# Performance work log

Measured on AMD Instinct MI355X. Metric: run time of the kernel, lower is better.

The kernel has to match this reference:

```python
"""Hybrid decoder trunk: 4 interleaved layers alternating two causal token mixers.

Layer i uses mixer (i mod 2): even layers = widened short gated convolution mixer (LFM2 style),
odd layers = widened dilated sliding-window attention (LongNet mixture of dilations) with QK-norm
and a T5 relative-position bias table shared by all attention layers. Each layer is a single
pre-RMSNorm residual sub-layer whose branch carries a Mamba-style SiLU gate path.

Inputs:  x (BATCH, SEQ, D_MODEL) float32 plus per-layer weights (see setup_inputs).
Output:  (BATCH, SEQ, D_MODEL) residual stream after DEPTH layers.
"""
import math
import jax, jax.numpy as jnp
from jax import lax

D_MODEL = 1024
BATCH = 4
SEQ = 4096
DEPTH = 4

N_MIXERS = 2
CONV_EXPAND = 2
CONV_WIDTH = D_MODEL * CONV_EXPAND
CONV_K = 3
HEAD_DIM = 64
HEADS_PER_GROUP = D_MODEL // HEAD_DIM
DILATED_GROUPS = ((128, 1), (512, 4), (2048, 16))
N_GROUPS = len(DILATED_GROUPS)
ATTN_WIDTH = HEADS_PER_GROUP * HEAD_DIM
QKV_COLS = N_GROUPS * 3 * ATTN_WIDTH
BLOCK = 128
N_BUCKETS = 32
MAX_DISTANCE = 2048
EPS = 1e-6
N_CONV_LAYERS = (DEPTH + 1) // 2
N_ATTN_LAYERS = DEPTH // 2


def rms_norm(x, g):
    xf = x.astype(jnp.float32)
    y = xf * lax.rsqrt(jnp.mean(xf * xf, axis=-1, keepdims=True) + EPS)
    return (y * g.astype(jnp.float32)).astype(x.dtype)


def t5_bucket(dist):
    """Causal T5 bucket of a non-negative token distance (int32)."""
    max_exact = N_BUCKETS // 2
    d = jnp.maximum(dist, 1).astype(jnp.float32)
    large = max_exact + (jnp.log(d / max_exact) / math.log(MAX_DISTANCE / max_exact)
                         * (N_BUCKETS - max_exact)).astype(jnp.int32)
    large = jnp.minimum(large, N_BUCKETS - 1)
    return jnp.where(dist < max_exact, dist, large)


def short_conv_mixer(h, w_in, w_conv, w_out):
    """y = W_out( silu(z) * B * conv3(C * u) ), causal depthwise width-3 conv.
    h: (B,S,D); w_in: (D, 4*E); w_conv: (K, E); w_out: (E, D)."""
    S = h.shape[1]
    proj = h @ w_in
    b_gate, c_gate, u, z = jnp.split(proj, 4, axis=-1)
    v = c_gate * u
    vp = jnp.pad(v, ((0, 0), (CONV_K - 1, 0), (0, 0)))
    conv = sum(w_conv[k] * vp[:, k:k + S] for k in range(CONV_K))
    y = b_gate * conv * jax.nn.silu(z)
    return y @ w_out


def dilated_group_attention(q, k, v, bias_tab, window, dilation):
    """Causal dilated sliding-window attention for one head group.
    Query t attends to keys t - dilation*j, j = 0..window/dilation, gathered by stride:
    the sequence is split into `dilation` residue classes, each a dense sub-sequence on which
    the pattern is a causal local window, evaluated with banded 128-query blocks.
    q,k,v: (B,S,H,Dh); bias_tab: (N_BUCKETS, H).
    Returns out (B,S,H,Dh) and log softmax denominator lse (B,S,H) in float32."""
    B, S, H, Dh = q.shape
    L = S // dilation
    nb = -(-L // BLOCK)
    Lp = nb * BLOCK
    span = window // dilation

    def to_sub(t):
        t = t.reshape(B, L, dilation, H, Dh).transpose(0, 2, 3, 1, 4)
        t = jnp.pad(t, ((0, 0), (0, 0), (0, 0), (0, Lp - L), (0, 0)))
        return t.reshape(B, dilation, H, nb, BLOCK, Dh)

    def band(t):
        prev = jnp.pad(t, ((0, 0), (0, 0), (0, 0), (1, 0), (0, 0), (0, 0)))[:, :, :, :-1]
        return jnp.concatenate([prev, t], axis=4)

    qs = to_sub(q)
    kb = band(to_sub(k))
    vb = band(to_sub(v))
    logits = jnp.einsum('brhnqd,brhnkd->brhnqk', qs, kb).astype(jnp.float32) * (HEAD_DIM ** -0.5)

    a = jnp.arange(BLOCK)[:, None]
    kk = jnp.arange(2 * BLOCK)[None, :]
    step = BLOCK + a - kk
    blk = jnp.arange(nb)[:, None, None]
    key_pos = (blk - 1) * BLOCK + kk[None]
    valid = (step >= 0) & (step <= span) & (key_pos >= 0)
    bucket = t5_bucket(jnp.clip(step, 0, span) * dilation)
    bias = bias_tab.astype(jnp.float32)[bucket].transpose(2, 0, 1)[:, None]

    logits = jnp.where(valid, logits + bias, -jnp.inf)
    lse = jax.nn.logsumexp(logits, axis=-1)
    probs = jnp.exp(logits - lse[..., None])
    out = jnp.einsum('brhnqk,brhnkd->brhnqd', probs.astype(v.dtype), vb)

    out = out.reshape(B, dilation, H, Lp, Dh)[:, :, :, :L]
    out = out.transpose(0, 3, 1, 2, 4).reshape(B, S, H, Dh)
    lse = lse.reshape(B, dilation, H, Lp)[:, :, :, :L]
    lse = lse.transpose(0, 3, 1, 2).reshape(B, S, H)
    return out, lse


def dilated_attention_mixer(h, w_in, q_gain, k_gain, w_out, rel_bias):
    """Single combined projection -> 3 dilation groups (q,k,v each) + SiLU gate path.
    Group outputs of the same head slot are merged weighted by their softmax denominators.
    h: (B,S,D); w_in: (D, QKV_COLS + ATTN_WIDTH); q_gain/k_gain: (G, Dh);
    w_out: (ATTN_WIDTH, D); rel_bias: (N_BUCKETS, G*H)."""
    B, S, _ = h.shape
    proj = h @ w_in
    qkv = proj[..., :QKV_COLS].reshape(B, S, N_GROUPS, 3, HEADS_PER_GROUP, HEAD_DIM)
    z = proj[..., QKV_COLS:]
    outs, lses = [], []
    for g, (window, dilation) in enumerate(DILATED_GROUPS):
        q = rms_norm(qkv[:, :, g, 0], q_gain[g])
        k = rms_norm(qkv[:, :, g, 1], k_gain[g])
        bias_g = rel_bias[:, g * HEADS_PER_GROUP:(g + 1) * HEADS_PER_GROUP]
        o, l = dilated_group_attention(q, k, qkv[:, :, g, 2], bias_g, window, dilation)
        outs.append(o)
        lses.append(l)
    alpha = jax.nn.softmax(jnp.stack(lses, axis=0), axis=0)
    o = jnp.sum(alpha[..., None] * jnp.stack(outs, axis=0).astype(jnp.float32), axis=0)
    y = o.reshape(B, S, ATTN_WIDTH).astype(h.dtype) * jax.nn.silu(z)
    return y @ w_out


def setup_inputs(seed: int = 0) -> dict:
    key = jax.random.key(seed)
    ks = jax.random.split(key, 12)
    f32 = jnp.float32
    nc, na = N_CONV_LAYERS, N_ATTN_LAYERS
    x = jax.random.normal(ks[0], (BATCH, SEQ, D_MODEL), f32)
    conv_norm = 1.0 + 0.1 * jax.random.normal(ks[1], (nc, D_MODEL), f32)
    conv_w_in = jax.random.normal(ks[2], (nc, D_MODEL, 4 * CONV_WIDTH), f32) * D_MODEL ** -0.5
    conv_w = jax.random.normal(ks[3], (nc, CONV_K, CONV_WIDTH), f32) * CONV_K ** -0.5
    conv_w_out = jax.random.normal(ks[4], (nc, CONV_WIDTH, D_MODEL), f32) * CONV_WIDTH ** -0.5
    attn_norm = 1.0 + 0.1 * jax.random.normal(ks[5], (na, D_MODEL), f32)
    attn_w_in = jax.random.normal(ks[6], (na, D_MODEL, QKV_COLS + ATTN_WIDTH), f32) * D_MODEL ** -0.5
    attn_q_gain = 1.0 + 0.1 * jax.random.normal(ks[7], (na, N_GROUPS, HEAD_DIM), f32)
    attn_k_gain = 1.0 + 0.1 * jax.random.normal(ks[8], (na, N_GROUPS, HEAD_DIM), f32)
    attn_w_out = jax.random.normal(ks[9], (na, ATTN_WIDTH, D_MODEL), f32) * ATTN_WIDTH ** -0.5
    rel_bias = 0.5 * jax.random.normal(ks[10], (N_BUCKETS, N_GROUPS * HEADS_PER_GROUP), f32)
    return {"x": x, "conv_norm": conv_norm, "conv_w_in": conv_w_in, "conv_w": conv_w,
            "conv_w_out": conv_w_out, "attn_norm": attn_norm, "attn_w_in": attn_w_in,
            "attn_q_gain": attn_q_gain, "attn_k_gain": attn_k_gain, "attn_w_out": attn_w_out,
            "rel_bias": rel_bias}


def reference(x, conv_norm, conv_w_in, conv_w, conv_w_out, attn_norm, attn_w_in,
              attn_q_gain, attn_k_gain, attn_w_out, rel_bias):
    for i in range(DEPTH):
        j = i // N_MIXERS
        if i % N_MIXERS == 0:
            h = rms_norm(x, conv_norm[j])
            x = x + short_conv_mixer(h, conv_w_in[j], conv_w[j], conv_w_out[j])
        else:
            h = rms_norm(x, attn_norm[j])
            x = x + dilated_attention_mixer(h, attn_w_in[j], attn_q_gain[j], attn_k_gain[j],
                                            attn_w_out[j], rel_bias)
    return x
```

## Files before the change

### kernel.hip

```cpp
#include <hip/hip_runtime.h>
#include <cstdio>
#include <cstdint>
#include <cmath>
#define MK_PER_PHASE 0
#define OPT_C1 1
#define OPT_RES 1
#define OPT_A1 1
#define OPT_A3 1
#define OPT_A2 1
namespace pg8 {
#define PG8_LAS __attribute__((address_space(3)))
typedef unsigned short bf16_t;
typedef short bf16x8 __attribute__((ext_vector_type(8)));
typedef float f32x4 __attribute__((ext_vector_type(4)));
typedef unsigned u32x4 __attribute__((ext_vector_type(4)));
constexpr int BM = 256, BK = 64, HALF = 128, HTB = HALF * BK * 2  , STAGE_BYTES = 8 * HTB, NXCD = 8, WGM = 8;

__host__ __device__ __forceinline__ int lds_byte(int r, int c) { const int st = (r >> 4) * 2 + (c >> 5), rr = r & 15, cc = c & 31, ob = rr * 64 + cc * 2; return st * 1024 + (ob ^ (((ob >> 9) & 1) << 5)); }
__host__ __device__ __forceinline__ void stage_rc(int b, int& R, int& C) { const int st = b / 1024, sb = b % 1024, swz = sb ^ (((sb >> 9) & 1) << 5); R = (st >> 1) * 16 + swz / 64; C = (st & 1) * 32 + (swz % 64) / 2; }
__host__ __device__ __forceinline__ int perm32(int rho) { const int n = rho >> 4, i = rho & 15; return 8 * (i >> 2) + 4 * n + (i & 3); }

struct Unit { int pm, pn; };
struct Gemm { const bf16_t* A; const bf16_t* Bt; int M, N, K; };

// ... 330 lines not shown
                for (int n = 0; n < 2; ++n) {
                    *(f32x4*)(xout + off + bj * 128 + n * 16) = xn[bj][n];
                    v2u w; w.x = pk2(xn[bj][n][0], xn[bj][n][1]); w.y = pk2(xn[bj][n][2], xn[bj][n][3]);
                    *(v2u*)(xb + off + bj * 128 + n * 16) = w;
                }
            ss += __shfl_xor(ss, 16); ss += __shfl_xor(ss, 32);
            if (fq == 0) ssq[(size_t)(u.pm * 256 + ai * 128 + wr * 64 + m * 16 + fr) * 16 + u.pn * 4 + wc] = ss;
        }
    }
};
struct QKV {
    static constexpr bool PERM = true, AFTER_DRAIN = false, DUP = (DUP_EPI != 0);
    const float* ssq; bf16_t* Q; bf16_t* K; bf16_t* Vv; const float* qg; const float* kg;
    __device__ __forceinline__ void operator()(const f32x4 (&acc)[2][2][4][2], const Unit& u, int wr, int wc, int fr, int fq) const {
        const int which = u.pn >> 2, h = (u.pn & 3) * 4 + wc;
        bf16_t* base = Q + (ptrdiff_t)(which == 1) * (K - Q) + (ptrdiff_t)(which == 2) * (Vv - Q);
        const float* gp = qg + (ptrdiff_t)(which == 1) * (kg - qg); const float gsc = which == 0 ? QSCALE : 1.0f; const bool nrm = which < 2;
        const f32x4 g00 = *(const f32x4*)(gp + 8 * fq), g01 = *(const f32x4*)(gp + 8 * fq + 4), g10 = *(const f32x4*)(gp + 32 + 8 * fq), g11 = *(const f32x4*)(gp + 32 + 8 * fq + 4);
        float rsv[2][4]; rows_rs(ssq, u.pm * 256 + wr * 64 + fr, fq, rsv);
#pragma unroll
        for (int ai = 0; ai < 2; ++ai)
#pragma unroll
            for (int m = 0; m < 4; ++m) {
                const int row = u.pm * 256 + ai * 128 + wr * 64 + m * 16 + fr;
                const float rs = rsv[ai][m];
                f32x4 v[2][2]; float ss = 0.f;
#pragma unroll
                for (int bj = 0; bj < 2; ++bj)
#pragma unroll
                    for (int n = 0; n < 2; ++n) { v[bj][n] = acc[ai][bj][m][n] * rs; const f32x4 t = v[bj][n]; ss += (t[0] * t[0] + t[1] * t[1]) + (t[2] * t[2] + t[3] * t[3]); }
                ss += __shfl_xor(ss, 16); ss += __shfl_xor(ss, 32);
                const float rn = gsc * __builtin_amdgcn_rsqf(ss * (1.0f / HD) + EPS);
#pragma unroll
                for (int bj = 0; bj < 2; ++bj) {
                    f32x4 a = v[bj][0], b = v[bj][1];
                    if (nrm) { a = a * (bj == 0 ? g00 : g10) * rn; b = b * (bj == 0 ? g01 : g11) * rn; }
                    v4u w; w.x = pk2(a[0], a[1]); w.y = pk2(a[2], a[3]); w.z = pk2(b[0], b[1]); w.w = pk2(b[2], b[3]);
                    *(v4u*)(base + (size_t)row * DM + h * HD + 32 * bj + 8 * fq) = w;
                }
            }
    }
};
struct ZMerge {
    static constexpr bool PERM = true, AFTER_DRAIN = false, DUP = false;
    const float* ssq; const bf16_t* O0; const bf16_t* O1; const bf16_t* O2; const float* lse; bf16_t* Y;
    struct RowIn { v4u a[2], b[2], c[2]; f32x4 sq; float l0, l1, l2; };
    __device__ __forceinline__ void load_row(RowIn& r, int row, int h, int fq) const {
        const size_t off = (size_t)row * DM + h * HD + 8 * fq;
        r.sq = *(const f32x4*)(ssq + (size_t)row * 16 + 4 * fq);
        r.l0 = lse[((size_t)0 * MROWS + row) * 16 + h]; r.l1 = lse[((size_t)1 * MROWS + row) * 16 + h]; r.l2 = lse[((size_t)2 * MROWS + row) * 16 + h];
#pragma unroll
        for (int bj = 0; bj < 2; ++bj) { r.a[bj] = *(const v4u*)(O0 + off + 32 * bj); r.b[bj] = *(const v4u*)(O1 + off + 32 * bj); r.c[bj] = *(const v4u*)(O2 + off + 32 * bj); }
    }
    __device__ __forceinline__ void operator()(const f32x4 (&acc)[2][2][4][2], const Unit& u, int wr, int wc, int fr, int fq) const {
        const int h = u.pn * 4 + wc, row0 = u.pm * 256 + wr * 64 + fr;
        RowIn in[2];
        load_row(in[0], row0, h, fq);
#pragma unroll
        for (int i = 0; i < 8; ++i) {
            const int ai = i >> 2, m = i & 3, row = row0 + ai * 128 + m * 16;
            if (i + 1 < 8) load_row(in[(i + 1) & 1], row0 + ((i + 1) >> 2) * 128 + ((i + 1) & 3) * 16, h, fq);
            const RowIn& r = in[i & 1];
            float tq = (r.sq[0] + r.sq[1]) + (r.sq[2] + r.sq[3]); tq += __shfl_xor(tq, 16); tq += __shfl_xor(tq, 32);
            const float rs = __builtin_amdgcn_rsqf(tq * (1.0f / DM) + EPS);
            const float mx = fmaxf(r.l0, fmaxf(r.l1, r.l2));
            float w0 = __builtin_amdgcn_exp2f(r.l0 - mx), w1 = __builtin_amdgcn_exp2f(r.l1 - mx), w2 = __builtin_amdgcn_exp2f(r.l2 - mx);
            const float inv = __builtin_amdgcn_rcpf(w0 + w1 + w2); w0 *= inv; w1 *= inv; w2 *= inv;
#pragma unroll
            for (int bj = 0; bj < 2; ++bj) {
                const v4u a = r.a[bj], b = r.b[bj], c = r.c[bj];
                float o[8];
#pragma unroll
                for (int k = 0; k < 4; ++k) { o[2 * k] = w0 * bflo(a[k]) + w1 * bflo(b[k]) + w2 * bflo(c[k]); o[2 * k + 1] = w0 * bfhi(a[k]) + w1 * bfhi(b[k]) + w2 * bfhi(c[k]); }
                const f32x4 z0 = acc[ai][bj][m][0] * rs, z1 = acc[ai][bj][m][1] * rs;
                float y[8];
#pragma unroll
                for (int k = 0; k < 4; ++k) { y[k] = o[k] * z0[k] * sigmoidf_(z0[k]); y[4 + k] = o[4 + k] * z1[k] * sigmoidf_(z1[k]); }
                v4u w; w.x = pk2(y[0], y[1]); w.y = pk2(y[2], y[3]); w.z = pk2(y[4], y[5]); w.w = pk2(y[6], y[7]);
                *(v4u*)(Y + (size_t)row * DM + h * HD + 32 * bj + 8 * fq) = w;
            }
        }
    }
};
}

namespace naive {
template <class AL, class BL, class EP>
__device__ __forceinline__ void gemm_tile(LAS float* sm, int K, int row0, const AL& al, const BL& bl, const EP& ep) {
    const int tid = threadIdx.x, tx = tid & 15, ty = tid >> 4;
    LAS float* sA = sm; LAS float* sB = sm + 16 * 132;
    float acc[4][4];
#pragma unroll
    for (int i = 0; i < 4; ++i)
#pragma unroll
        for (int j = 0; j < 4; ++j) acc[i][j] = 0.f;
    for (int k0 = 0; k0 < K; k0 += 16) {
#pragma unroll
        for (int i = 0; i < 4; ++i) { const int idx = tid + 512 * i, r = idx >> 4, kk = idx & 15; sA[kk * 132 + r] = al(row0 + r, k0 + kk); }
#pragma unroll
        for (int i = 0; i < 2; ++i) { const int idx = tid + 512 * i, kk = idx >> 6, c = idx & 63; sB[kk * 68 + c] = bl(k0 + kk, c); }
        __syncthreads();
#pragma unroll
        for (int kk = 0; kk < 16; ++kk) {
            float a[4], b[4];
#pragma unroll
            for (int i = 0; i < 4; ++i) a[i] = sA[kk * 132 + ty * 4 + i];
#pragma unroll
            for (int j = 0; j < 4; ++j) b[j] = sB[kk * 68 + tx + 16 * j];
#pragma unroll
            for (int i = 0; i < 4; ++i)
#pragma unroll
                for (int j = 0; j < 4; ++j) acc[i][j] = fmaf(a[i], b[j], acc[i][j]);
        }
        __syncthreads();
    }
#pragma unroll
    for (int i = 0; i < 4; ++i) ep(row0 + ty * 4 + i, tx, acc[i][0], acc[i][1], acc[i][2], acc[i][3]);
}
struct ALbf { const bf16* A; int ld; __device__ __forceinline__ float operator()(int r, int k) const { return bf2f(A[(size_t)r * ld + k]); } };
__device__ __forceinline__ float red16(float v) { v += __shfl_xor(v, 1); v += __shfl_xor(v, 2); v += __shfl_xor(v, 4); v += __shfl_xor(v, 8); return v; }

struct BLc1 { const float* w; const float* nrm; int ct; __device__ __forceinline__ float operator()(int k, int c) const { return w[(size_t)k * CN + (c >> 4) * CE + ct * 16 + (c & 15)] * nrm[k]; } };
struct EPc1 { const float* ssq; bf16* V; bf16* G; int ct;
    __device__ __forceinline__ void operator()(int row, int tx, float a0, float a1, float a2, float a3) const {
        const float rs = row_rs(ssq, row); const float b = a0 * rs, c = a1 * rs, u = a2 * rs, z = a3 * rs;
        const int e = ct * 16 + tx; V[(size_t)row * CE + e] = (bf16)f2bf(c * u); G[(size_t)row * CE + e] = (bf16)f2bf(b * z * sigmoidf_(z)); } };
__device__ __forceinline__ void c1(LAS float* sm, const bf16* xb, const float* ssq, const float* w, const float* nrm, bf16* V, bf16* G, int bid, int nb) {
    const int nct = CE / 16, ntile = (MROWS / 128) * nct;
    for (int t = bid; t < ntile; t += nb) { const int rt = t / nct, ct = t % nct; gemm_tile(sm, DM, rt * 128, ALbf{xb, DM}, BLc1{w, nrm, ct}, EPc1{ssq, V, G, ct}); }
}
struct BLres { const float* w; int ct; __device__ __forceinline__ float operator()(int k, int c) const { return w[(size_t)k * DM + ct * 64 + c]; } };
struct EPres { const float* xin; float* xout; bf16* xb; float* ssq; int ct;
    __device__ __forceinline__ void operator()(int row, int tx, float a0, float a1, float a2, float a3) const {
        const size_t o = (size_t)row * DM + ct * 64 + tx;
        const float x0 = xin[o] + a0, x1 = xin[o + 16] + a1, x2 = xin[o + 32] + a2, x3 = xin[o + 48] + a3;
        xout[o] = x0; xout[o + 16] = x1; xout[o + 32] = x2; xout[o + 48] = x3;
        xb[o] = (bf16)f2bf(x0); xb[o + 16] = (bf16)f2bf(x1); xb[o + 32] = (bf16)f2bf(x2); xb[o + 48] = (bf16)f2bf(x3);
        const float ss = red16((x0 * x0 + x1 * x1) + (x2 * x2 + x3 * x3));
        if (tx == 0) ssq[(size_t)row * 16 + ct] = ss; } };
__device__ __forceinline__ void resid(LAS float* sm, const bf16* A, int K, const float* w, const float* xin, float* xout, bf16* xb, float* ssq, int bid, int nb) {
    const int ntile = (MROWS / 128) * 16;
    for (int t = bid; t < ntile; t += nb) { const int rt = t / 16, ct = t % 16; gemm_tile(sm, K, rt * 128, ALbf{A, K}, BLres{w, ct}, EPres{xin, xout, xb, ssq, ct}); }
}
struct BLa1 { const float* w; const float* nrm; int col0; __device__ __forceinline__ float operator()(int k, int c) const { return w[(size_t)k * AN + col0 + c] * nrm[k]; } };
struct EPa1 { const float* ssq; bf16* dst; const float* gain; float sc; int h;
    __device__ __forceinline__ void operator()(int row, int tx, float a0, float a1, float a2, float a3) const {
        const float rs = row_rs(ssq, row); float v0 = a0 * rs, v1 = a1 * rs, v2 = a2 * rs, v3 = a3 * rs;
        const float ss = red16((v0 * v0 + v1 * v1) + (v2 * v2 + v3 * v3));
        if (gain) { const float rn = sc / sqrtf(ss * (1.0f / HD) + EPS); v0 *= rn * gain[tx]; v1 *= rn * gain[tx + 16]; v2 *= rn * gain[tx + 32]; v3 *= rn * gain[tx + 48]; }
        const size_t o = (size_t)row * DM + h * HD + tx;
        dst[o] = (bf16)f2bf(v0); dst[o + 16] = (bf16)f2bf(v1); dst[o + 32] = (bf16)f2bf(v2); dst[o + 48] = (bf16)f2bf(v3); } };
__device__ __forceinline__ void a1(LAS float* sm, const bf16* xb, const float* ssq, const float* w, const float* nrm, int g, const float* qg, const float* kg, bf16* Q, bf16* K, bf16* V, int bid, int nb) {
    const int ntile = (MROWS / 128) * 48;
    for (int t = bid; t < ntile; t += nb) { const int rt = t / 48, ct = t % 48, which = ct / 16, h = ct % 16;
        gemm_tile(sm, DM, rt * 128, ALbf{xb, DM}, BLa1{w, nrm, g * 3072 + which * 1024 + h * 64},
                  EPa1{ssq, which == 0 ? Q : (which == 1 ? K : V), which == 0 ? qg : (which == 1 ? kg : nullptr), which == 0 ? QSCALE : 1.0f, h}); }
}
struct EPa3 { const float* ssq; const bf16* O0; const bf16* O1; const bf16* O2; const float* lse; bf16* Y; int h;
    __device__ __forceinline__ void operator()(int row, int tx, float a0, float a1, float a2, float a3) const {
        const float rs = row_rs(ssq, row);
        const float l0 = lse[((size_t)0 * MROWS + row) * 16 + h], l1 = lse[((size_t)1 * MROWS + row) * 16 + h], l2 = lse[((size_t)2 * MROWS + row) * 16 + h];
        const float mx = fmaxf(l0, fmaxf(l1, l2)); float w0 = exp2f(l0 - mx), w1 = exp2f(l1 - mx), w2 = exp2f(l2 - mx); const float inv = 1.0f / (w0 + w1 + w2); w0 *= inv; w1 *= inv; w2 *= inv;
        const float zz[4] = {a0 * rs, a1 * rs, a2 * rs, a3 * rs};
#pragma unroll
        for (int j = 0; j < 4; ++j) { const size_t o = (size_t)row * DM + h * HD + tx + 16 * j;
            const float ov = w0 * bf2f(O0[o]) + w1 * bf2f(O1[o]) + w2 * bf2f(O2[o]); Y[o] = (bf16)f2bf(ov * zz[j] * sigmoidf_(zz[j])); } } };
__device__ __forceinline__ void a3(LAS float* sm, const bf16* xb, const float* ssq, const float* w, const float* nrm, const bf16* O0, const bf16* O1, const bf16* O2, const float* lse, bf16* Y, int bid, int nb) {
    const int ntile = (MROWS / 128) * 16;
    for (int t = bid; t < ntile; t += nb) { const int rt = t / 16, h = t % 16; gemm_tile(sm, DM, rt * 128, ALbf{xb, DM}, BLa1{w, nrm, QKVC + h * 64}, EPa3{ssq, O0, O1, O2, lse, Y, h}); }
}
__device__ __forceinline__ void a2(bf16* QO, const bf16* K, const bf16* V, const float* biasT  , float* lse  , int dil, int gtid, int gthreads) {
    for (int idx = gtid; idx < MROWS * NH; idx += gthreads) {
        const int row = idx >> 4, h = idx & 15, t = row & (SEQ - 1);
        bf16* qp = QO + (size_t)row * DM + h * HD;
        float q[64], o[64];
#pragma unroll
        for (int c = 0; c < 8; ++c) { const v4u w = *(const v4u*)(qp + 8 * c);
#pragma unroll
            for (int i = 0; i < 4; ++i) { q[8 * c + 2 * i] = bflo(w[i]); q[8 * c + 2 * i + 1] = bfhi(w[i]); } }
#pragma unroll
        for (int d = 0; d < 64; ++d) o[d] = 0.f;
        float m = -INFINITY, l = 0.f;
        for (int j = 0; j <= 128; ++j) {
            const int tk = t - dil * j; if (tk < 0) break;
            const size_t ko = (size_t)(row - dil * j) * DM + h * HD;
            float s = 0.f;
#pragma unroll
            for (int c = 0; c < 8; ++c) { const v4u w = *(const v4u*)(K + ko + 8 * c);
#pragma unroll
                for (int i = 0; i < 4; ++i) { s = fmaf(q[8 * c + 2 * i], bflo(w[i]), s); s = fmaf(q[8 * c + 2 * i + 1], bfhi(w[i]), s); } }
            s += biasT[h * 132 + j];
            const float mn = fmaxf(m, s), f = exp2f(m - mn), p = exp2f(s - mn);
            l = l * f + p; m = mn;
#pragma unroll
            for (int c = 0; c < 8; ++c) { const v4u w = *(const v4u*)(V + ko + 8 * c);
#pragma unroll
                for (int i = 0; i < 4; ++i) { o[8 * c + 2 * i] = o[8 * c + 2 * i] * f + p * bflo(w[i]); o[8 * c + 2 * i + 1] = o[8 * c + 2 * i + 1] * f + p * bfhi(w[i]); } }
        }
        const float il = 1.0f / l;
#pragma unroll
        for (int c = 0; c < 8; ++c) { v4u w;
#pragma unroll
            for (int i = 0; i < 4; ++i) w[i] = pk2(o[8 * c + 2 * i] * il, o[8 * c + 2 * i + 1] * il);
            *(v4u*)(qp + 8 * c) = w; }
        lse[(size_t)row * 16 + h] = m + log2f(l);
    }
}
}

template <int MODE> __device__ __forceinline__ int wt_dest_row(int n) {
    if (MODE == 1) { const int type = n >> 11, e = n & 2047, pn = e >> 6, el = e & 63; return 256 * pn + 128 * (type >> 1) + 32 * (el >> 4) + 16 * (type & 1) + (el & 15); }
    if (MODE == 3) { const int blk = n >> 10, r = n & 1023, h = r >> 6, d = r & 63; return blk * 1024 + 256 * (h >> 2) + 128 * (d >> 5) + 32 * (h & 3) + (d & 31); }
    return n;
}
template <int MODE> __device__ __forceinline__ void p0_transpose_item(const float* W, int K, int N, const float* scale, bf16* WT, LAS float* scr  , int item, int lane) {
    const int nblk = N / 64, kb = item / nblk, nb = item % nblk, k0 = 64 * kb, n0 = 64 * nb;
    const int kr = lane >> 4, c4 = lane & 15;
    f32x4 v[16];
#pragma unroll
    for (int i = 0; i < 16; ++i) v[i] = *(const GAS f32x4*)(W + (size_t)(k0 + 4 * i + kr) * N + n0 + 4 * c4);
#pragma unroll
    for (int i = 0; i < 16; ++i) { const float s = scale ? scale[k0 + 4 * i + kr] : 1.0f; LAS float* d = scr + (4 * i + kr) * 65 + 4 * c4;
        d[0] = v[i][0] * s; d[1] = v[i][1] * s; d[2] = v[i][2] * s; d[3] = v[i][3] * s; }
    LDS_WAIT(); asm volatile("" ::: "memory");
    const int c = lane & 7, nl = lane >> 3;
#pragma unroll
    for (int j = 0; j < 8; ++j) { const int n = nl + 8 * j; const LAS float* s = scr + (8 * c) * 65 + n;
        v4u o; o.x = pk2(s[0 * 65], s[1 * 65]); o.y = pk2(s[2 * 65], s[3 * 65]); o.z = pk2(s[4 * 65], s[5 * 65]); o.w = pk2(s[6 * 65], s[7 * 65]);
        *(GAS v4u*)(WT + (size_t)wt_dest_row<MODE>(n0 + n) * K + k0 + 8 * c) = o; }
    LDS_WAIT(); asm volatile("" ::: "memory");
}
struct Ptrs {
    const float *x, *conv_norm, *conv_w_in, *conv_w, *conv_w_out, *attn_norm, *attn_w_in, *q_gain, *k_gain, *attn_w_out, *rel_bias;
    float* out; unsigned char* ws;
};
__device__ __forceinline__ void p0_prologue(const Ptrs& P, LAS unsigned char* lds, int vcu, int G, int wave, int lane, int tid) {
    LAS float* scr = (LAS float*)(lds + wave * 16640);
    const int gw = vcu * 8 + wave, NGW = G * 8;
    bf16* W1 = (bf16*)(P.ws + WS_W1); bf16* W2 = (bf16*)(P.ws + WS_W2); bf16* W3 = (bf16*)(P.ws + WS_W3); bf16* W4 = (bf16*)(P.ws + WS_W4);
    constexpr int I1 = (DM / 64) * (CN / 64), I2 = (CE / 64) * (DM / 64), I3 = (DM / 64) * (AN / 64), I4 = (DM / 64) * (DM / 64), IL = I1 + I2 + I3 + I4;
    for (int it = gw; it < 2 * IL; it += NGW) {
        const int j = it / IL; int r = it % IL;
        if (r < I1) { p0_transpose_item<1>(P.conv_w_in + (size_t)j * DM * CN, DM, CN, P.conv_norm + j * DM, W1 + (size_t)j * CN * DM, scr, r, lane); continue; } r -= I1;
        if (r < I2) { p0_transpose_item<0>(P.conv_w_out + (size_t)j * CE * DM, CE, DM, nullptr, W2 + (size_t)j * DM * CE, scr, r, lane); continue; } r -= I2;
        if (r < I3) { p0_transpose_item<3>(P.attn_w_in + (size_t)j * DM * AN, DM, AN, P.attn_norm + j * DM, W3 + (size_t)j * AN * DM, scr, r, lane); continue; } r -= I3;
        p0_transpose_item<0>(P.attn_w_out + (size_t)j * DM * DM, DM, DM, nullptr, W4 + (size_t)j * DM * DM, scr, r, lane);
    }
    bf16* XB = (bf16*)(P.ws + WS_XB); float* SSQ = (float*)(P.ws + WS_SSQ);
    for (int m = 2 * gw; m < MROWS; m += 2 * NGW) {
        const GAS f32x4* xr = (const GAS f32x4*)(P.x + (size_t)m * DM) + lane;
        GAS v2u* o8 = (GAS v2u*)(XB + (size_t)m * DM) + lane;
        f32x4 v[8];
#pragma unroll
        for (int jj = 0; jj < 8; ++jj) v[jj] = xr[64 * jj];
        float s0 = 0.f, s1 = 0.f;
#pragma unroll
        for (int jj = 0; jj < 8; ++jj) { const f32x4 t = v[jj]; const float q = (t.x * t.x + t.y * t.y) + (t.z * t.z + t.w * t.w); if (jj < 4) s0 += q; else s1 += q;
            v2u w; w.x = pk2(t.x, t.y); w.y = pk2(t.z, t.w); o8[64 * jj] = w; }
        s0 = wave_sum(s0); s1 = wave_sum(s1);
        if (lane < 32) SSQ[(size_t)m * 16 + lane] = lane == 0 ? s0 : (lane == 16 ? s1 : 0.f);
    }
    float* BT = (float*)(P.ws + WS_BIAS);
    for (int i = vcu * 512 + tid; i < NG * NH * 132; i += G * 512) {
        const int g = i / (NH * 132), r = i % (NH * 132), h = r / 132, st = r % 132;
        const int dil = g == 0 ? 1 : (g == 1 ? 4 : 16);
        BT[i] = st <= 128 ? P.rel_bias[t5_bucket(st * dil) * (NG * NH) + g * NH + h] * LOG2E : 0.f;
    }
}
template <bool WRAP> __device__ __forceinline__ void conv_pass(const bf16* V, const bf16* GY, bf16* OUT, const float* cw  , int gtid, int gthreads) {
    for (int idx = gtid; idx < MROWS * (CE / 8); idx += gthreads) {
        const int row = idx / (CE / 8), e0 = (idx % (CE / 8)) * 8, t = row & (SEQ - 1);
        const size_t o = (size_t)row * CE + e0;
        const v4u g = *(const v4u*)(GY + o), v2 = *(const v4u*)(V + o);
        v4u v1 = (v4u){0u, 0u, 0u, 0u}, v0 = (v4u){0u, 0u, 0u, 0u};
        if (t >= 1) v1 = *(const v4u*)(V + o - CE);
        if (t >= 2) v0 = *(const v4u*)(V + o - 2 * CE);
        float w0[8], w1[8], w2[8];
#pragma unroll
        for (int c = 0; c < 2; ++c) { const f32x4 a = *(const f32x4*)(cw + e0 + 4 * c), b = *(const f32x4*)(cw + CE + e0 + 4 * c), d = *(const f32x4*)(cw + 2 * CE + e0 + 4 * c);
#pragma unroll
            for (int i = 0; i < 4; ++i) { w0[4 * c + i] = a[i]; w1[4 * c + i] = b[i]; w2[4 * c + i] = d[i]; } }
        float y[8];
#pragma unroll
        for (int i = 0; i < 4; ++i) {
            y[2 * i] = bflo(g[i]) * (w0[2 * i] * bflo(v0[i]) + w1[2 * i] * bflo(v1[i]) + w2[2 * i] * bflo(v2[i]));
            y[2 * i + 1] = bfhi(g[i]) * (w0[2 * i + 1] * bfhi(v0[i]) + w1[2 * i + 1] * bfhi(v1[i]) + w2[2 * i + 1] * bfhi(v2[i]));
        }
        v4u w; w.x = pk2(y[0], y[1]); w.y = pk2(y[2], y[3]); w.z = pk2(y[4], y[5]); w.w = pk2(y[6], y[7]);
        *(v4u*)(OUT + (WRAP ? (o & (size_t)(16 * 1024 * 1024 - 1)) : o)) = w;
    }
}

namespace attn {
typedef float f32x16 __attribute__((ext_vector_type(16)));
typedef short s16x4 __attribute__((ext_vector_type(4)));
typedef short v4i16_t __attribute__((ext_vector_type(4)));
constexpr int L_K = 0, L_V = 49152, L_B = 98304, L_O = 118784, L_END = 151552, L_WS = 151552 + 256;
static_assert(L_O + 8 * 4096 == L_END && L_B + 5 * 4096 == L_O, "attention LDS map");
__device__ __forceinline__ int crow(int r, int hi) { return (r & 3) + 8 * (r >> 2) + 4 * hi; }
__device__ __forceinline__ s16x4 vtr(LAS const unsigned char* p) { return __builtin_bit_cast(s16x4, __builtin_amdgcn_ds_read_tr16_b64_v4i16((LAS v4i16_t*)p)); }
__device__ __forceinline__ float swapmax(float m) { auto rr = __builtin_amdgcn_permlane32_swap(__float_as_uint(m), __float_as_uint(m), false, false); return fmaxf(__uint_as_float(rr[0]), __uint_as_float(rr[1])); }
__device__ __forceinline__ float swapsum(float m) { auto rr = __builtin_amdgcn_permlane32_swap(__float_as_uint(m), __float_as_uint(m), false, false); return __uint_as_float(rr[0]) + __uint_as_float(rr[1]); }

template <int DIL> __device__ __forceinline__ void phase(LAS unsigned char* lds, const bf16* QO, bf16* OUT, const bf16* Kg, const bf16* Vg, const float* biasT  , float* lse  , int vcu, int G) {
    const int tid = threadIdx.x, lane = tid & 63, r32 = lane & 31, hi = lane >> 5;
    const int w = __builtin_amdgcn_readfirstlane(tid >> 6);
    constexpr int CPC = (SEQ / DIL) / 256;
    constexpr int NJS = BATCH * NH * 16;
    int cur_bh = -1;
    for (int id = vcu * 4; id < NJS; id += ((id & 3) == 3) ? (G * 4 - 3) : 1) {
        const int bh = id >> 4, sub = id & 15, c = sub / CPC, ck = sub % CPC;
        const int b = bh >> 4, h = bh & 15, n0 = ck * 256;
        const size_t rowb = (size_t)b * SEQ;
#pragma unroll
        for (int i = 0; i < 12; ++i) {
            const int p = w * 12 + i, kb = p < 48 ? p : p - 48;
            const int row = kb * 8 + (lane >> 3), pc = lane & 7;
            int pos = n0 - 128 + row; pos = pos < 0 ? 0 : pos;
            const size_t ro = (rowb + (size_t)pos * DIL + c) * DM + h * HD;
            if (p < 48) {
                __builtin_amdgcn_global_load_lds((const unsigned*)(Kg + ro + ((pc ^ ((row >> 1) & 7)) * 8)), (LAS unsigned*)(lds + L_K + kb * 1024), 16, 0, 0);
            } else {
                __builtin_amdgcn_global_load_lds((const unsigned*)(Vg + ro + ((((pc >> 2) ^ ((row >> 1) & 1)) * 32) + (pc & 3) * 8)), (LAS unsigned*)(lds + L_V + kb * 1024), 16, 0, 0);
            }
        }
        const size_t qrow = rowb + (size_t)(n0 + 32 * w + r32) * DIL + c;
        bf16x8 qr[4];
#pragma unroll
        for (int d0 = 0; d0 < 4; ++d0) qr[d0] = *(const bf16x8*)(QO + qrow * DM + h * HD + d0 * 16 + hi * 8);
        if (bh != cur_bh) {
            cur_bh = bh;
#pragma unroll
            for (int i = 0; i < 10; ++i) {
                const int e = tid + 512 * i, j = e >> 10, rem = e & 1023, rg = rem >> 8, ln = (rem & 255) >> 2, i4 = rem & 3;
                const int r = 4 * rg + i4, a = ln & 31, hh = ln >> 5, kk = 32 * j + crow(r, hh), step = 128 + a - kk;
                float val = -INFINITY;
                if (step >= 0 && step <= 128) val = biasT[h * 132 + step];
                ((LAS float*)(lds + L_B))[e] = val;
            }
        }
        asm volatile("s_waitcnt vmcnt(0)" ::: "memory");
        __syncthreads();
        const int jstart = (n0 == 0 && w < 4) ? 4 - w : 0;
        f32x16 S[5];
#pragma unroll
        for (int j = 0; j < 5; ++j) {
            if (j < jstart) {
#pragma unroll
                for (int r = 0; r < 16; ++r) S[j][r] = -INFINITY;
            } else {
                f32x16 cinit;
#pragma unroll
                for (int rg = 0; rg < 4; ++rg) { const f32x4 t = *(const LAS f32x4*)(lds + L_B + j * 4096 + rg * 1024 + lane * 16); cinit[4 * rg] = t[0]; cinit[4 * rg + 1] = t[1]; cinit[4 * rg + 2] = t[2]; cinit[4 * rg + 3] = t[3]; }
#pragma unroll
                for (int d0 = 0; d0 < 4; ++d0) {
                    const bf16x8 kf = *(const LAS bf16x8*)(lds + L_K + (32 * w + 32 * j + r32) * 128 + (((2 * d0 + hi) ^ ((r32 >> 1) & 7)) * 16));
                    cinit = __builtin_amdgcn_mfma_f32_32x32x16_bf16(kf, qr[d0], cinit, 0, 0, 0);
                }
                S[j] = cinit;
            }
        }
        float m = -INFINITY;
#pragma unroll
        for (int j = 0; j < 5; ++j)
#pragma unroll
            for (int r = 0; r < 16; ++r) m = fmaxf(m, S[j][r]);
        m = swapmax(m);
        float lsum = 0.f;
#pragma unroll
        for (int j = 0; j < 5; ++j)
#pragma unroll
            for (int r = 0; r < 16; ++r) { const float p = __builtin_amdgcn_exp2f(S[j][r] - m); S[j][r] = p; lsum += p; }
        lsum = swapsum(lsum);
        f32x16 o[2];
#pragma unroll
        for (int r = 0; r < 16; ++r) { o[0][r] = 0.f; o[1][r] = 0.f; }
        const int vq = (lane & 15) >> 2, vx = (vq >> 1) & 1;
        const LAS unsigned char* vrow = lds + L_V + (32 * w + 4 * hi + vq) * 128 + ((lane >> 4) & 1) * 32 + (lane & 3) * 8;
        const LAS unsigned char* vbh[2] = {vrow + vx * 64, vrow + (1 - vx) * 64};
#pragma unroll
        for (int j = 0; j < 5; ++j)
#pragma unroll
            for (int s = 0; s < 2; ++s) {
                v4u pw; pw.x = pk2(S[j][8 * s], S[j][8 * s + 1]); pw.y = pk2(S[j][8 * s + 2], S[j][8 * s + 3]); pw.z = pk2(S[j][8 * s + 4], S[j][8 * s + 5]); pw.w = pk2(S[j][8 * s + 6], S[j][8 * s + 7]);
                const bf16x8 pa = __builtin_bit_cast(bf16x8, pw);
#pragma unroll
                for (int d0 = 0; d0 < 2; ++d0) {
                    const s16x4 lo = vtr(vbh[d0] + (32 * j + 16 * s) * 128), hh = vtr(vbh[d0] + (32 * j + 16 * s + 8) * 128);
                    const bf16x8 vf = (bf16x8){lo[0], lo[1], lo[2], lo[3], hh[0], hh[1], hh[2], hh[3]};
                    o[d0] = __builtin_amdgcn_mfma_f32_32x32x16_bf16(pa, vf, o[d0], 0, 0, 0);
                }
            }
        LAS float* wsf = (LAS float*)(lds + L_WS) + w * 64;
        if (hi == 0) { wsf[r32] = lsum; lse[qrow * 16 + h] = m + log2f(lsum); }
        asm volatile("s_waitcnt lgkmcnt(0)" ::: "memory");
        float rli[16];
#pragma unroll
        for (int r = 0; r < 16; ++r) rli[r] = __builtin_amdgcn_rcpf(wsf[crow(r, hi)]);
        LAS bf16* stg = (LAS bf16*)(lds + L_O) + w * 2048;
#pragma unroll
        for (int r = 0; r < 16; ++r) { const int orow = crow(r, hi);
#pragma unroll
            for (int d0 = 0; d0 < 2; ++d0) stg[orow * 64 + d0 * 32 + r32] = (bf16)(pk2(o[d0][r] * rli[r], 0.f) & 0xffffu); }
        asm volatile("s_waitcnt lgkmcnt(0)" ::: "memory");
#pragma unroll
        for (int i = 0; i < 4; ++i) { const int row = i * 8 + (lane >> 3), ch = lane & 7; const v4u v = *(const LAS v4u*)(stg + row * 64 + ch * 8);
            *(v4u*)(OUT + (rowb + (size_t)(n0 + 32 * w + row) * DIL + c) * DM + h * HD + ch * 8) = v; }
        __syncthreads();
    }
}
}

#ifndef OPT_C1
#define OPT_C1 0
#endif
#ifndef OPT_RES
#define OPT_RES 0
#endif
#ifndef OPT_A1
#define OPT_A1 0
#endif
#ifndef OPT_A2
#define OPT_A2 0
#endif
#ifndef OPT_A3
#define OPT_A3 0
#endif
#ifndef DUP_A2
#define DUP_A2 0
#endif
#ifndef DUP_A1
#define DUP_A1 0
#endif
#ifndef DUP_C1
#define DUP_C1 0
#endif
#ifndef DUP_A3
#define DUP_A3 0
#endif
#ifndef DUP_P0
#define DUP_P0 0
#endif
#ifndef DUP_C3
#define DUP_C3 0
#endif
#ifndef DUP_C2
#define DUP_C2 0
#endif
#ifndef DUP_BAR
#define DUP_BAR 0
#endif
#ifndef MK_PER_PHASE
#define MK_PER_PHASE 1
#endif
constexpr int LDS_BYTES = 155648;
constexpr int MISC_OFF = 151552;
struct Args { const float* in[11]; float* out; unsigned char* ws; int ph_lo, ph_hi; };

template <int PH> __device__ __forceinline__ void run_phase(const Args& args, LAS unsigned char* lds) {
    const int tid = threadIdx.x, lane = tid & 63, wave = __builtin_amdgcn_readfirstlane(tid >> 6);
    const int G = gridDim.x, bx = blockIdx.x, vcu = (G % 8 == 0) ? (bx % 8) * (G / 8) + bx / 8 : bx;
    unsigned char* ws = args.ws;
    float* SSQ = (float*)(ws + WS_SSQ); bf16* XB = (bf16*)(ws + WS_XB);
    LAS float* smf = (LAS float*)lds;
    const int gtid = vcu * 512 + tid, gthreads = G * 512;
    (void)lane; (void)wave; (void)smf; (void)gtid; (void)gthreads; (void)SSQ; (void)XB;
    if constexpr (PH == 0) {
        Ptrs P;
        P.x = args.in[0]; P.conv_norm = args.in[1]; P.conv_w_in = args.in[2]; P.conv_w = args.in[3]; P.conv_w_out = args.in[4]; P.attn_norm = args.in[5];
        P.attn_w_in = args.in[6]; P.q_gain = args.in[7]; P.k_gain = args.in[8]; P.attn_w_out = args.in[9]; P.rel_bias = args.in[10]; P.out = args.out; P.ws = args.ws;
#if DUP_P0
        p0_prologue(P, lds, vcu, G, wave, lane, tid);
#endif
        p0_prologue(P, lds, vcu, G, wave, lane, tid);
    } else {
        constexpr int p = PH - 1, j = p / 11, s = p % 11;
        if constexpr (s == 0) {
            bf16* CV = (bf16*)(ws + WS_CV); bf16* CG = (bf16*)(ws + WS_CG);
#if OPT_C1
            pg8::Gemm g{XB, (const bf16*)(ws + WS_W1) + (size_t)j * CN * DM, MROWS, CN, DM}; pg8::StaticOrder S; S.init(MROWS, CN, G, bx);
            epi::ConvIn E{SSQ, CV, CG};
#if DUP_C1
            pg8::gemm_phase<epi::ConvIn, pg8::StaticOrder, true, true>(lds, g, S, E);
#endif
            pg8::gemm_phase<epi::ConvIn, pg8::StaticOrder, true, true>(lds, g, S, E);
#else
            naive::c1(smf, XB, SSQ, args.in[2] + (size_t)j * DM * CN, args.in[1] + j * DM, CV, CG, bx, G);
#endif
        } else if constexpr (s == 1) {
#if DUP_C2
            conv_pass<true>((const bf16*)(ws + WS_CV), (bf16*)(ws + WS_CG), (bf16*)(ws + WS_END), args.in[3] + (size_t)j * 3 * CE, gtid, gthreads);
#endif
            conv_pass<false>((const bf16*)(ws + WS_CV), (bf16*)(ws + WS_CG), (bf16*)(ws + WS_CG), args.in[3] + (size_t)j * 3 * CE, gtid, gthreads);
        } else if constexpr (s == 2 || s == 10) {
            const bf16* A = (const bf16*)(ws + (s == 2 ? WS_CG : WS_Y)); constexpr int K = s == 2 ? CE : DM;
            const float* xin = (j == 0 && s == 2) ? args.in[0] : args.out;
#if OPT_RES
            pg8::Gemm g{A, (const bf16*)(ws + (s == 2 ? WS_W2 : WS_W4)) + (size_t)j * DM * K, MROWS, DM, K}; pg8::StaticOrder S; S.init(MROWS, DM, G, bx);
            epi::Resid E{xin, args.out, XB, SSQ};
#if DUP_C3
            if constexpr (j == 0 && s == 2) pg8::gemm_phase<epi::Resid, pg8::StaticOrder, false, true>(lds, g, S, E);
#endif
            pg8::gemm_phase<epi::Resid, pg8::StaticOrder, false, true>(lds, g, S, E);
#else
            naive::resid(smf, A, K, s == 2 ? args.in[4] + (size_t)j * CE * DM : args.in[9] + (size_t)j * DM * DM, xin, args.out, XB, SSQ, bx, G);
#endif
        } else if constexpr (s == 9) {
            const bf16* O0 = (const bf16*)(ws + WS_QO); const bf16* O1 = O0 + (size_t)MROWS * DM; const bf16* O2 = O1 + (size_t)MROWS * DM;
            float* LSE = (float*)(ws + WS_LSE); bf16* YB = (bf16*)(ws + WS_Y);
#if OPT_A3
            pg8::Gemm g{XB, (const bf16*)(ws + WS_W3) + (size_t)j * AN * DM + (size_t)QKVC * DM, MROWS, DM, DM}; pg8::StaticOrder S; S.init(MROWS, DM, G, bx);
            epi::ZMerge E{SSQ, O0, O1, O2, LSE, YB};
#if DUP_A3
            pg8::gemm_phase<epi::ZMerge, pg8::StaticOrder, false, true>(lds, g, S, E);
#endif
            pg8::gemm_phase<epi::ZMerge, pg8::StaticOrder, false, true>(lds, g, S, E);
#else
            naive::a3(smf, XB, SSQ, args.in[6] + (size_t)j * DM * AN, args.in[5] + j * DM, O0, O1, O2, LSE, YB, bx, G);
#endif
        } else {
            constexpr int g = (s - 3) >> 1; bf16* QO = (bf16*)(ws + WS_QO) + (size_t)g * MROWS * DM;
            bf16* KB = (bf16*)(ws + WS_K); bf16* VB = (bf16*)(ws + WS_V);
            if constexpr (((s - 3) & 1) == 0) {
#if OPT_A1
                pg8::Gemm gm{XB, (const bf16*)(ws + WS_W3) + (size_t)j * AN * DM + (size_t)g * 3072 * DM, MROWS, 3072, DM}; pg8::StaticOrder S; S.init(MROWS, 3072, G, bx);
                epi::QKV E{SSQ, QO, KB, VB, args.in[7] + (j * NG + g) * HD, args.in[8] + (j * NG + g) * HD};
#if DUP_A1
                pg8::gemm_phase<epi::QKV, pg8::StaticOrder, true, true>(lds, gm, S, E);
#endif
                pg8::gemm_phase<epi::QKV, pg8::StaticOrder, true, true>(lds, gm, S, E);
#else
                naive::a1(smf, XB, SSQ, args.in[6] + (size_t)j * DM * AN, args.in[5] + j * DM, g, args.in[7] + (j * NG + g) * HD, args.in[8] + (j * NG + g) * HD, QO, KB, VB, bx, G);
#endif
            } else {
                constexpr int dil = g == 0 ? 1 : (g == 1 ? 4 : 16);
                float* LSE = (float*)(ws + WS_LSE); const float* BT = (const float*)(ws + WS_BIAS);
#if OPT_A2
#if DUP_A2
                attn::phase<dil>(lds, QO, (bf16*)(ws + WS_END), KB, VB, BT + g * NH * 132, LSE + (size_t)g * MROWS * 16, vcu, G);
#endif
                attn::phase<dil>(lds, QO, QO, KB, VB, BT + g * NH * 132, LSE + (size_t)g * MROWS * 16, vcu, G);
#else
                naive::a2(QO, KB, VB, BT + g * NH * 132, LSE + (size_t)g * MROWS * 16, dil, gtid, gthreads);
#endif
            }
        }
    }
}

__global__ void __launch_bounds__(512, 2) mk_fwd(Args args) {
    extern __shared__ __attribute__((aligned(16))) unsigned char lds_raw[];
    LAS unsigned char* lds = (LAS unsigned char*)lds_raw;
    volatile LAS unsigned* MISC = (volatile LAS unsigned*)(lds + MISC_OFF);
    for (int u = threadIdx.x; u < (LDS_BYTES - MISC_OFF) / 4; u += 512) ((LAS unsigned*)(lds + MISC_OFF))[u] = 0u;
    __syncthreads();
    gu32* ctl = (gu32*)(args.ws + WS_CTL);
    XcdBarrier bar; bar.bar = (unsigned*)(ctl + CW_BAR); bar.x = 0; bar.st = nullptr;
    const int lo = args.ph_lo, hi = args.ph_hi;
    if (hi - lo > 1) bar = xcd_barrier_post((unsigned*)(ctl + CW_BAR), MISC + 8);
#if DUP_BAR
#define RUN(k) if (lo <= (k) && (k) < hi) { run_phase<(k)>(args, lds); if ((k) + 1 < hi) { xcd_barrier(bar); xcd_barrier(bar); } }
#else
#define RUN(k) if (lo <= (k) && (k) < hi) { run_phase<(k)>(args, lds); if ((k) + 1 < hi) xcd_barrier(bar); }
#endif
    RUN(0) RUN(1) RUN(2) RUN(3) RUN(4) RUN(5) RUN(6) RUN(7) RUN(8) RUN(9) RUN(10) RUN(11)
    RUN(12) RUN(13) RUN(14) RUN(15) RUN(16) RUN(17) RUN(18) RUN(19) RUN(20) RUN(21) RUN(22)
#undef RUN
}

extern "C" void kernel_launch(void* const* d_in, const int* in_sizes, int n_in, void* d_out, int out_size, void* d_ws, size_t ws_size, hipStream_t stream) {
    static int grid = 0;
    if (grid == 0) {
        if (n_in != 11 || in_sizes[0] != MROWS * DM || out_size != MROWS * DM || ws_size < WS_END) { fprintf(stderr, "kernel_launch: unexpected shapes (n_in %d, ws %zu); nothing launched\n", n_in, ws_size); grid = -1; return; }
        int dev = 0, cus = 0, per_cu = 0;
        if (hipGetDevice(&dev) != hipSuccess || hipDeviceGetAttribute(&cus, hipDeviceAttributeMultiprocessorCount, dev) != hipSuccess) { grid = -1; return; }
        if (hipFuncSetAttribute((const void*)mk_fwd, hipFuncAttributeMaxDynamicSharedMemorySize, LDS_BYTES) != hipSuccess) { fprintf(stderr, "kernel_launch: hipFuncSetAttribute failed\n"); grid = -1; return; }
        if (hipOccupancyMaxActiveBlocksPerMultiprocessor(&per_cu, (const void*)mk_fwd, 512, LDS_BYTES) != hipSuccess || per_cu < 1) { fprintf(stderr, "kernel_launch: occupancy query says %d blocks per CU; nothing launched\n", per_cu); (void)hipGetLastError(); grid = -1; return; }
        grid = cus;
    }
    if (grid < 0) return;
    (void)hipMemsetAsync((char*)d_ws + WS_CTL, 0, CTL_ZERO_BYTES, stream);
    Args a{};
    for (int i = 0; i < 11; ++i) a.in[i] = (const float*)d_in[i];
    a.out = (float*)d_out; a.ws = (unsigned char*)d_ws;
#if MK_PER_PHASE
    for (int ph = 0; ph < NPHASE; ++ph) { a.ph_lo = ph; a.ph_hi = ph + 1; hipLaunchKernelGGL(mk_fwd, dim3(grid), dim3(512), LDS_BYTES, stream, a); }
#else
    a.ph_lo = 0; a.ph_hi = NPHASE; hipLaunchKernelGGL(mk_fwd, dim3(grid), dim3(512), LDS_BYTES, stream, a);
#endif
}
```

Measured before the change: 1.847 ms.

## Software-pipeline K/V/Q loads across attention jobs with split barriers

Restructures the dilated attention phase loop so the next job's K tile and Q fragments are issued right after the current QK^T MFMAs, and the next V tile after the PV MFMAs. Loads go through inline-asm global_load_lds with explicit vmcnt waits, so global-memory latency overlaps with softmax and PV compute instead of sitting behind a full wait at the top of each job. This adds more barriers and hand-counted vmcnt values, which are fragile: a wrong count or a reordered store would silently corrupt the K/V tiles.

```diff
diff --git a/kernel.hip b/kernel.hip
--- a/kernel.hip
+++ b/kernel.hip
@@ -656,45 +656,56 @@
 __device__ __forceinline__ float swapmax(float m) { auto rr = __builtin_amdgcn_permlane32_swap(__float_as_uint(m), __float_as_uint(m), false, false); return fmaxf(__uint_as_float(rr[0]), __uint_as_float(rr[1])); }
 __device__ __forceinline__ float swapsum(float m) { auto rr = __builtin_amdgcn_permlane32_swap(__float_as_uint(m), __float_as_uint(m), false, false); return __uint_as_float(rr[0]) + __uint_as_float(rr[1]); }
 
+#define ATT_BAR() asm volatile("s_waitcnt lgkmcnt(0)\n\ts_barrier" ::: "memory")
+__device__ __forceinline__ void glds16(const void* gsrc, unsigned lds_dst) { unsigned keep;
+    asm volatile("s_mov_b32 %0, m0\n\ts_mov_b32 m0, %2\n\ts_nop 0\n\tglobal_load_lds_dwordx4 %1, off\n\ts_mov_b32 m0, %0" : "=&s"(keep) : "v"(gsrc), "s"(lds_dst) : "memory"); }
+template <int DIL> struct Job {
+    int bh, c, n0, h; size_t rowb;
+    __device__ __forceinline__ void decode(int id) { constexpr int CPC = (SEQ / DIL) / 256; bh = id >> 4; const int sub = id & 15; c = sub / CPC; n0 = (sub % CPC) * 256; h = bh & 15; rowb = (size_t)(bh >> 4) * SEQ; }
+};
+template <int DIL, bool ISV> __device__ __forceinline__ void issue_kv(LAS unsigned char* lds, const bf16* src, const Job<DIL>& J, int w, int lane) {
+#pragma unroll
+    for (int i = 0; i < 6; ++i) {
+        const int kb = w * 6 + i, row = kb * 8 + (lane >> 3), pc = lane & 7;
+        int pos = J.n0 - 128 + row; pos = pos < 0 ? 0 : pos;
+        const size_t ro = (J.rowb + (size_t)pos * DIL + J.c) * DM + J.h * HD;
+        const int sw = ISV ? ((((pc >> 2) ^ ((row >> 1) & 1)) * 32) + (pc & 3) * 8) : ((pc ^ ((row >> 1) & 7)) * 8);
+        glds16(src + ro + sw, (unsigned)__builtin_amdgcn_readfirstlane((int)((unsigned)(uintptr_t)lds + (ISV ? L_V : L_K) + kb * 1024)));
+    }
+}
+__device__ __forceinline__ void ld16_asm(bf16x8& dst, const bf16* p) { asm volatile("global_load_dwordx4 %0, %1, off" : "=v"(dst) : "v"(p) : "memory"); }
+
 template <int DIL> __device__ __forceinline__ void phase(LAS unsigned char* lds, const bf16* QO, bf16* OUT, const bf16* Kg, const bf16* Vg, const float* biasT  , float* lse  , int vcu, int G) {
     const int tid = threadIdx.x, lane = tid & 63, r32 = lane & 31, hi = lane >> 5;
     const int w = __builtin_amdgcn_readfirstlane(tid >> 6);
-    constexpr int CPC = (SEQ / DIL) / 256;
     constexpr int NJS = BATCH * NH * 16;
-    int cur_bh = -1;
-    for (int id = vcu * 4; id < NJS; id += ((id & 3) == 3) ? (G * 4 - 3) : 1) {
-        const int bh = id >> 4, sub = id & 15, c = sub / CPC, ck = sub % CPC;
-        const int b = bh >> 4, h = bh & 15, n0 = ck * 256;
-        const size_t rowb = (size_t)b * SEQ;
-#pragma unroll
-        for (int i = 0; i < 12; ++i) {
-            const int p = w * 12 + i, kb = p < 48 ? p : p - 48;
-            const int row = kb * 8 + (lane >> 3), pc = lane & 7;
-            int pos = n0 - 128 + row; pos = pos < 0 ? 0 : pos;
-            const size_t ro = (rowb + (size_t)pos * DIL + c) * DM + h * HD;
-            if (p < 48) {
-                __builtin_amdgcn_global_load_lds((const unsigned*)(Kg + ro + ((pc ^ ((row >> 1) & 7)) * 8)), (LAS unsigned*)(lds + L_K + kb * 1024), 16, 0, 0);
-            } else {
-                __builtin_amdgcn_global_load_lds((const unsigned*)(Vg + ro + ((((pc >> 2) ^ ((row >> 1) & 1)) * 32) + (pc & 3) * 8)), (LAS unsigned*)(lds + L_V + kb * 1024), 16, 0, 0);
-            }
-        }
-        const size_t qrow = rowb + (size_t)(n0 + 32 * w + r32) * DIL + c;
-        bf16x8 qr[4];
-#pragma unroll
-        for (int d0 = 0; d0 < 4; ++d0) qr[d0] = *(const bf16x8*)(QO + qrow * DM + h * HD + d0 * 16 + hi * 8);
-        if (bh != cur_bh) {
-            cur_bh = bh;
+    int id = vcu * 4;
+    if (id >= NJS) return;
+    Job<DIL> J; J.decode(id);
+    bf16x8 q0, q1, q2, q3;
+    issue_kv<DIL, false>(lds, Kg, J, w, lane);
+    { const bf16* qp = QO + (J.rowb + (size_t)(J.n0 + 32 * w + r32) * DIL + J.c) * DM + J.h * HD + hi * 8; ld16_asm(q0, qp); ld16_asm(q1, qp + 16); ld16_asm(q2, qp + 32); ld16_asm(q3, qp + 48); }
+    issue_kv<DIL, true>(lds, Vg, J, w, lane);
+    int cur_bh = -1; bool first = true;
+    for (;;) {
+        const int nid = id + (((id & 3) == 3) ? (G * 4 - 3) : 1);
+        const bool has_next = nid < NJS;
+        Job<DIL> JN; JN.decode(has_next ? nid : id);
+        if (J.bh != cur_bh) {
+            cur_bh = J.bh;
 #pragma unroll
             for (int i = 0; i < 10; ++i) {
                 const int e = tid + 512 * i, j = e >> 10, rem = e & 1023, rg = rem >> 8, ln = (rem & 255) >> 2, i4 = rem & 3;
                 const int r = 4 * rg + i4, a = ln & 31, hh = ln >> 5, kk = 32 * j + crow(r, hh), step = 128 + a - kk;
                 float val = -INFINITY;
-                if (step >= 0 && step <= 128) val = biasT[h * 132 + step];
+                if (step >= 0 && step <= 128) val = biasT[J.h * 132 + step];
                 ((LAS float*)(lds + L_B))[e] = val;
             }
         }
-        asm volatile("s_waitcnt vmcnt(0)" ::: "memory");
-        __syncthreads();
+        if (first) { first = false; asm volatile("s_waitcnt vmcnt(6)" : "+v"(q0), "+v"(q1), "+v"(q2), "+v"(q3) :: "memory"); }
+        ATT_BAR();
+        const int n0 = J.n0, h = J.h, c = J.c; const size_t rowb = J.rowb;
+        const size_t qrow = rowb + (size_t)(n0 + 32 * w + r32) * DIL + c;
         const int jstart = (n0 == 0 && w < 4) ? 4 - w : 0;
         f32x16 S[5];
 #pragma unroll
@@ -709,11 +720,17 @@
 #pragma unroll
                 for (int d0 = 0; d0 < 4; ++d0) {
                     const bf16x8 kf = *(const LAS bf16x8*)(lds + L_K + (32 * w + 32 * j + r32) * 128 + (((2 * d0 + hi) ^ ((r32 >> 1) & 7)) * 16));
-                    cinit = __builtin_amdgcn_mfma_f32_32x32x16_bf16(kf, qr[d0], cinit, 0, 0, 0);
+                    cinit = __builtin_amdgcn_mfma_f32_32x32x16_bf16(kf, d0 == 0 ? q0 : (d0 == 1 ? q1 : (d0 == 2 ? q2 : q3)), cinit, 0, 0, 0);
                 }
                 S[j] = cinit;
             }
         }
+        ATT_BAR();
+        bf16x8 n0q, n1q, n2q, n3q;
+        if (has_next) {
+            issue_kv<DIL, false>(lds, Kg, JN, w, lane);
+            const bf16* qp = QO + (JN.rowb + (size_t)(JN.n0 + 32 * w + r32) * DIL + JN.c) * DM + JN.h * HD + hi * 8; ld16_asm(n0q, qp); ld16_asm(n1q, qp + 16); ld16_asm(n2q, qp + 32); ld16_asm(n3q, qp + 48);
+        }
         float m = -INFINITY;
 #pragma unroll
         for (int j = 0; j < 5; ++j)
@@ -726,6 +743,8 @@
 #pragma unroll
             for (int r = 0; r < 16; ++r) { const float p = __builtin_amdgcn_exp2f(S[j][r] - m); S[j][r] = p; lsum += p; }
         lsum = swapsum(lsum);
+        if (has_next) asm volatile("s_waitcnt vmcnt(10)" ::: "memory"); else asm volatile("s_waitcnt vmcnt(0)" ::: "memory");
+        ATT_BAR();
         f32x16 o[2];
 #pragma unroll
         for (int r = 0; r < 16; ++r) { o[0][r] = 0.f; o[1][r] = 0.f; }
@@ -745,6 +764,8 @@
                     o[d0] = __builtin_amdgcn_mfma_f32_32x32x16_bf16(pa, vf, o[d0], 0, 0, 0);
                 }
             }
+        ATT_BAR();
+        if (has_next) issue_kv<DIL, true>(lds, Vg, JN, w, lane);
         LAS float* wsf = (LAS float*)(lds + L_WS) + w * 64;
         if (hi == 0) { wsf[r32] = lsum; lse[qrow * 16 + h] = m + log2f(lsum); }
         asm volatile("s_waitcnt lgkmcnt(0)" ::: "memory");
@@ -760,9 +781,13 @@
 #pragma unroll
         for (int i = 0; i < 4; ++i) { const int row = i * 8 + (lane >> 3), ch = lane & 7; const v4u v = *(const LAS v4u*)(stg + row * 64 + ch * 8);
             *(v4u*)(OUT + (rowb + (size_t)(n0 + 32 * w + row) * DIL + c) * DM + h * HD + ch * 8) = v; }
-        __syncthreads();
-    }
-}
+        if (!has_next) break;
+        asm volatile("s_waitcnt vmcnt(6)" : "+v"(n0q), "+v"(n1q), "+v"(n2q), "+v"(n3q) :: "memory");
+        id = nid; J = JN; q0 = n0q; q1 = n1q; q2 = n2q; q3 = n3q;
+    }
+    asm volatile("s_waitcnt vmcnt(0) lgkmcnt(0)\n\ts_barrier" ::: "memory");
+}
+#undef ATT_BAR
 }
 
 #ifndef OPT_C1
```

After: 1.814 ms. About the same (-1.8%).
